# Optimization experiments

Measured on AMD Instinct MI355X. Metric: run time of the kernel, lower is better.

## Reference

```python
import jax, jax.numpy as jnp
from jax import lax
import numpy as np

D_MODEL = 2048
BATCH = 4
SEQ = 4096
DEPTH = 2

HEAD_DIM = 128
EPS = 1e-6
A_HEADS = 8
A_KV_HEADS = 2
A_GROUP = A_HEADS // A_KV_HEADS
A_WINDOW = 128
A_BLOCK = 128
B_HEADS = 4
GRID_W = 64
NB_ROWS_MAX = 8
NB_COLS = 16
C_HEADS = 4
C_Q_RANK = 512
C_KV_RANK = 256
C_NOPE = 128
C_ROPE = 64
C_V = 128
C_BLOCK = 128
ROPE_THETA = 10000.0
A_Q = A_HEADS * HEAD_DIM
A_KV = A_KV_HEADS * HEAD_DIM
B_W = B_HEADS * HEAD_DIM
C_OUT = C_HEADS * C_V
D_MIX = A_Q + B_W + C_OUT
IN_SPLITS = (A_Q, A_KV, A_KV, B_W, B_W, B_W, C_Q_RANK, C_KV_RANK, C_ROPE)
D_IN = A_Q + 2 * A_KV + 3 * B_W + C_Q_RANK + C_KV_RANK + C_ROPE
PEER_HEADS = 8
PEER_KEYS = 128
PEER_EXPERTS = PEER_KEYS * PEER_KEYS
PEER_KEY_DIM = 128
PEER_TOPK = 16
PEER_CHUNK = 128


def rms_norm(x, g):
    xf = x.astype(jnp.float32)
    y = xf * lax.rsqrt(jnp.mean(xf * xf, axis=-1, keepdims=True) + EPS)
    return (y * g.astype(jnp.float32)).astype(x.dtype)


def alibi_slopes(n):
    return jnp.asarray([2.0 ** (-8.0 * (h + 1) / n) for h in range(n)], dtype=jnp.float32)


def apply_rope(x):
    s_len, d = x.shape[1], x.shape[-1]
    half = d // 2
    inv = ROPE_THETA ** (-jnp.arange(half, dtype=jnp.float32) / half)
    ang = jnp.arange(s_len, dtype=jnp.float32)[:, None] * inv[None, :]
    cos = jnp.cos(ang)[None, :, None, :]
    sin = jnp.sin(ang)[None, :, None, :]
    x1 = x[..., :half].astype(jnp.float32)
    x2 = x[..., half:].astype(jnp.float32)
    return jnp.concatenate([x1 * cos - x2 * sin, x1 * sin + x2 * cos], axis=-1).astype(x.dtype)


def window_gqa_attention(q, k, v, sink):
    bsz, s_len = q.shape[0], q.shape[1]
    nb = s_len // A_BLOCK
    qb = q.reshape(bsz, nb, A_BLOCK, A_KV_HEADS, A_GROUP, HEAD_DIM)

    def band(t):
        tb = t.reshape(bsz, nb, A_BLOCK, A_KV_HEADS, HEAD_DIM)
        tp = jnp.pad(tb, ((0, 0), (1, 1), (0, 0), (0, 0), (0, 0)))
        return jnp.concatenate([tp[:, :-2], tp[:, 1:-1], tp[:, 2:]], axis=2)

    kb, vb = band(k), band(v)
    s = jnp.einsum('bnqkgd,bnskd->bnkgqs', qb, kb).astype(jnp.float32) * (HEAD_DIM ** -0.5)
    blk = jnp.arange(nb)[:, None, None] * A_BLOCK
    q_pos = blk + jnp.arange(A_BLOCK)[None, :, None]
    k_pos = blk + jnp.arange(3 * A_BLOCK)[None, None, :] - A_BLOCK
    dist = jnp.abs(q_pos - k_pos)
    valid = (dist <= A_WINDOW) & (k_pos >= 0) & (k_pos < s_len)
    slopes = alibi_slopes(A_HEADS).reshape(A_KV_HEADS, A_GROUP)
    s = s - slopes[None, None, :, :, None, None] * dist[None, :, None, None].astype(jnp.float32)
    s = jnp.where(valid[None, :, None, None], s, -jnp.inf)
    sk = sink.astype(jnp.float32).reshape(A_KV_HEADS, A_GROUP)[None, None, :, :, None, None]
    m = jnp.maximum(jnp.max(s, axis=-1, keepdims=True), sk)
    p = jnp.exp(s - m)
    p = p / (jnp.sum(p, axis=-1, keepdims=True) + jnp.exp(sk - m))
    o = jnp.einsum('bnkgqs,bnskd->bnqkgd', p.astype(v.dtype), vb)
    return o.reshape(bsz, s_len, A_Q)


def neighbourhood_attention(q, k, v, rel_bias):
    bsz, s_len = q.shape[0], q.shape[1]
    rows = s_len // GRID_W
    kr = min(NB_ROWS_MAX, rows)
    qg = jnp.moveaxis(q.reshape(bsz, rows, GRID_W, B_HEADS, HEAD_DIM), 1, 0)
    kg = k.reshape(bsz, rows, GRID_W, B_HEADS, HEAD_DIM)
    vg = v.reshape(bsz, rows, GRID_W, B_HEADS, HEAD_DIM)
    col = jnp.arange(GRID_W)
    c_start = jnp.clip(col - NB_COLS // 2, 0, GRID_W - NB_COLS)
    col_ok = (col[None, :] >= c_start[:, None]) & (col[None, :] < c_start[:, None] + NB_COLS)
    dc_idx = jnp.clip(col[None, :] - col[:, None] + NB_COLS - 1, 0, 2 * NB_COLS - 2)
    scale = HEAD_DIM ** -0.5

    def one_row(args):
        r, q_r = args
        r_start = jnp.clip(r - kr // 2, 0, rows - kr)
        k_r = lax.dynamic_slice_in_dim(kg, r_start, kr, axis=1)
        v_r = lax.dynamic_slice_in_dim(vg, r_start, kr, axis=1)
        dr_idx = r_start + jnp.arange(kr) - r + NB_ROWS_MAX - 1
        bias = rel_bias[:, dr_idx[None, :, None], dc_idx[:, None, :]].astype(jnp.float32)
        bias = jnp.where(col_ok[None, :, None, :], bias, -jnp.inf)
        s = jnp.einsum('bqhd,brkhd->bhqrk', q_r, k_r).astype(jnp.float32) * scale + bias[None]
        p = jax.nn.softmax(s.reshape(bsz, B_HEADS, GRID_W, kr * GRID_W), axis=-1)
        p = p.reshape(bsz, B_HEADS, GRID_W, kr, GRID_W).astype(v_r.dtype)
        return jnp.einsum('bhqrk,brkhd->bqhd', p, v_r)

    o = lax.map(one_row, (jnp.arange(rows), qg))
    return jnp.moveaxis(o, 0, 1).reshape(bsz, s_len, B_W)


def mla_attention(c_q, c_kv, k_rope, g_cq, g_ckv, w_uq, w_ukv):
    bsz, s_len = c_q.shape[0], c_q.shape[1]
    q = (rms_norm(c_q, g_cq) @ w_uq).reshape(bsz, s_len, C_HEADS, C_NOPE + C_ROPE)
    q_nope = q[..., :C_NOPE]
    q_pe = apply_rope(q[..., C_NOPE:])
    kv = (rms_norm(c_kv, g_ckv) @ w_ukv).reshape(bsz, s_len, C_HEADS, C_NOPE + C_V)
    k_nope = kv[..., :C_NOPE]
    v = kv[..., C_NOPE:]
    k_pe = apply_rope(k_rope[:, :, None, :])[:, :, 0]
    nb = s_len // C_BLOCK
    scale = (C_NOPE + C_ROPE) ** -0.5

    def to_blocks(t):
        return jnp.moveaxis(t.reshape(bsz, nb, C_BLOCK, *t.shape[2:]), 1, 0)

    def one_block(args):
        qn, qp = args
        s = (jnp.einsum('bqhd,bkhd->bhqk', qn, k_nope)
             + jnp.einsum('bqhd,bkd->bhqk', qp, k_pe)).astype(jnp.float32) * scale
        p = jax.nn.softmax(s, axis=-1).astype(v.dtype)
        return jnp.einsum('bhqk,bkhd->bqhd', p, v)

    o = lax.map(one_block, (to_blocks(q_nope), to_blocks(q_pe)))
    return jnp.moveaxis(o, 0, 1).reshape(bsz, s_len, C_OUT)


def hybrid_mixer(xn, w_in, a_sink, b_rel_bias, c_q_norm, c_kv_norm, c_w_uq, c_w_ukv, out_norm, w_o):
    bsz, s_len, _ = xn.shape
    h = xn @ w_in
    cuts = [int(c) for c in np.cumsum(IN_SPLITS)[:-1]]
    qa, ka, va, qb, kb, vb, cq, ckv, kr = jnp.split(h, cuts, axis=-1)
    o_a = window_gqa_attention(qa.reshape(bsz, s_len, A_HEADS, HEAD_DIM),
                               ka.reshape(bsz, s_len, A_KV_HEADS, HEAD_DIM),
                               va.reshape(bsz, s_len, A_KV_HEADS, HEAD_DIM), a_sink)
    o_b = neighbourhood_attention(qb.reshape(bsz, s_len, B_HEADS, HEAD_DIM),
                                  kb.reshape(bsz, s_len, B_HEADS, HEAD_DIM),
                                  vb.reshape(bsz, s_len, B_HEADS, HEAD_DIM), b_rel_bias)
    o_c = mla_attention(cq, ckv, kr, c_q_norm, c_kv_norm, c_w_uq, c_w_ukv)
    o = jnp.concatenate([rms_norm(o_a, out_norm[:A_Q]),
                         rms_norm(o_b, out_norm[A_Q:A_Q + B_W]),
                         rms_norm(o_c, out_norm[A_Q + B_W:])], axis=-1)
    return o @ w_o


def peer_ffn(x, w_q, sub_keys, u, vv):
    bsz, s_len, d = x.shape
    q = (x @ w_q).reshape(bsz, s_len, PEER_HEADS, 2, PEER_KEY_DIM // 2).astype(jnp.float32)
    s = jnp.einsum('bshcd,cnd->bshcn', q, sub_keys.astype(jnp.float32))
    top_s, top_i = lax.top_k(s, PEER_TOPK)
    cand_s = (top_s[..., 0, :, None] + top_s[..., 1, None, :]).reshape(bsz, s_len, PEER_HEADS, PEER_TOPK * PEER_TOPK)
    cand_i = (top_i[..., 0, :, None] * PEER_KEYS + top_i[..., 1, None, :]).reshape(bsz, s_len, PEER_HEADS, PEER_TOPK * PEER_TOPK)
    best_s, best_j = lax.top_k(cand_s, PEER_TOPK)
    idx = jnp.take_along_axis(cand_i, best_j, axis=-1)
    g = jax.nn.softmax(best_s, axis=-1).astype(x.dtype)
    n_tok = bsz * s_len
    n_sel = PEER_HEADS * PEER_TOPK
    xc = x.reshape(n_tok // PEER_CHUNK, PEER_CHUNK, d)
    ic = idx.reshape(n_tok // PEER_CHUNK, PEER_CHUNK, n_sel)
    gc = g.reshape(n_tok // PEER_CHUNK, PEER_CHUNK, n_sel)

    def chunk(args):
        xt, it, gt = args
        a = jnp.einsum('td,tkd->tk', xt, u[it])
        hsel = jax.nn.gelu(a) * gt
        return jnp.einsum('tk,tkd->td', hsel, vv[it])

    y = lax.map(chunk, (xc, ic, gc))
    return y.reshape(bsz, s_len, d)


def setup_inputs(seed: int = 0) -> dict:
    key = jax.random.key(seed)
    ks = jax.random.split(key, 17)
    f32 = jnp.float32

    def nrm(k, shape, scale):
        return jax.random.normal(k, shape, f32) * scale

    def gain(k, shape):
        return 1.0 + 0.05 * jax.random.normal(k, shape, f32)

    return {
        'x': nrm(ks[0], (BATCH, SEQ, D_MODEL), 1.0),
        'ln1': gain(ks[1], (DEPTH, D_MODEL)),
        'w_in': nrm(ks[2], (DEPTH, D_MODEL, D_IN), D_MODEL ** -0.5),
        'a_sink': nrm(ks[3], (DEPTH, A_HEADS), 1.0),
        'b_rel_bias': nrm(ks[4], (DEPTH, B_HEADS, 2 * NB_ROWS_MAX - 1, 2 * NB_COLS - 1), 0.5),
        'c_q_norm': gain(ks[5], (DEPTH, C_Q_RANK)),
        'c_kv_norm': gain(ks[6], (DEPTH, C_KV_RANK)),
        'c_w_uq': nrm(ks[7], (DEPTH, C_Q_RANK, C_HEADS * (C_NOPE + C_ROPE)), C_Q_RANK ** -0.5),
        'c_w_ukv': nrm(ks[8], (DEPTH, C_KV_RANK, C_HEADS * (C_NOPE + C_V)), C_KV_RANK ** -0.5),
        'out_norm': gain(ks[9], (DEPTH, D_MIX)),
        'w_o': nrm(ks[10], (DEPTH, D_MIX, D_MODEL), D_MIX ** -0.5),
        'ln2': gain(ks[11], (DEPTH, D_MODEL)),
        'peer_w_q': nrm(ks[12], (DEPTH, D_MODEL, PEER_HEADS * PEER_KEY_DIM), D_MODEL ** -0.5),
        'peer_sub_keys': nrm(ks[13], (DEPTH, 2, PEER_KEYS, PEER_KEY_DIM // 2), (PEER_KEY_DIM // 2) ** -0.5),
        'peer_u': nrm(ks[14], (DEPTH, PEER_EXPERTS, D_MODEL), D_MODEL ** -0.5),
        'peer_v': nrm(ks[15], (DEPTH, PEER_EXPERTS, D_MODEL), PEER_TOPK ** -0.5),
        'final_norm': gain(ks[16], (D_MODEL,)),
    }


def reference(x, ln1, w_in, a_sink, b_rel_bias, c_q_norm, c_kv_norm, c_w_uq, c_w_ukv, out_norm, w_o,
              ln2, peer_w_q, peer_sub_keys, peer_u, peer_v, final_norm):
    for l in range(DEPTH):
        x = x + hybrid_mixer(rms_norm(x, ln1[l]), w_in[l], a_sink[l], b_rel_bias[l], c_q_norm[l],
                             c_kv_norm[l], c_w_uq[l], c_w_ukv[l], out_norm[l], w_o[l])
        x = x + peer_ffn(rms_norm(x, ln2[l]), peer_w_q[l], peer_sub_keys[l], peer_u[l], peer_v[l])
    return rms_norm(x, final_norm)
```

## Files before the change

kernel.hip:

```cpp
#include <hip/hip_runtime.h>
#include <hip/hip_cooperative_groups.h>
#include <cstdio>
namespace cg = cooperative_groups;

#ifndef MEGA
#define MEGA 1
#endif

#define DI __device__ __forceinline__
typedef unsigned short u16;
typedef unsigned int u32;
using bf16x8 = __attribute__((ext_vector_type(8))) short;
using f32x16 = __attribute__((ext_vector_type(16))) float;
typedef __bf16 bf16x2_t __attribute__((ext_vector_type(2)));
typedef float float2_t __attribute__((ext_vector_type(2)));
typedef unsigned int u32x4 __attribute__((ext_vector_type(4)));
typedef unsigned int u32x2 __attribute__((ext_vector_type(2)));

constexpr int T = 16384, SEQ = 4096, DM = 2048, HLD = 4096;
constexpr int NTHR = 512, NWAVE = 8;
constexpr int NEXP = 16384;
constexpr float EPS = 1e-6f;
constexpr float LOG2E = 1.4426950408889634f;
constexpr float QSCALE_AB = 0.08838834764831845f * LOG2E;
// ... 74 lines not shown
  u += 0x7fffu + ((u >> 16) & 1u);
  return (u16)(u >> 16);
}
DI u32 pack2bf(float a, float b) {
  float2_t f = {a, b};
  bf16x2_t r = __builtin_convertvector(f, bf16x2_t);
  return __builtin_bit_cast(u32, r);
}
DI float bf_lo(u32 w) { return __uint_as_float(w << 16); }
DI float bf_hi(u32 w) { return __uint_as_float(w & 0xffff0000u); }
DI int crow(int r, int h) { return (r & 3) + 8 * (r >> 2) + 4 * h; }
DI float wave_sum(float v) {
#pragma unroll
  for (int o = 32; o >= 1; o >>= 1) v += __shfl_xor(v, o);
  return v;
}
DI float ssq8(u32x4 w) {
  float s = 0.f, a;
  a = bf_lo(w.x); s += a * a; a = bf_hi(w.x); s += a * a;
  a = bf_lo(w.y); s += a * a; a = bf_hi(w.y); s += a * a;
  a = bf_lo(w.z); s += a * a; a = bf_hi(w.z); s += a * a;
  a = bf_lo(w.w); s += a * a; a = bf_hi(w.w); s += a * a;
  return s;
}
DI bool gemm_tile_map(int it, int MT, int NT, int& mt, int& nt) {
  const int b = obid(), x = b & 7, nb = gridDim.x >> 3;
  const int li = it * nb + (b >> 3);
  const int nrn = (NT + 7) >> 3, nrect = (MT >> 3) * nrn;
  const int q = x + 8 * (li >> 6);
  if (q >= nrect) { mt = -1; nt = 0; return false; }
  const int in = li & 63;
  mt = (q / nrn) * 8 + (in >> 3);
  nt = (q % nrn) * 8 + (in & 7);
  return nt < NT;
}

constexpr int GM = 256, GN = 256;
DI u32x4 scale8(u32x4 w, float sc) {
  w.x = pack2bf(bf_lo(w.x) * sc, bf_hi(w.x) * sc);
  w.y = pack2bf(bf_lo(w.y) * sc, bf_hi(w.y) * sc);
  w.z = pack2bf(bf_lo(w.z) * sc, bf_hi(w.z) * sc);
  w.w = pack2bf(bf_lo(w.w) * sc, bf_hi(w.w) * sc);
  return w;
}
template <bool ROWNORM, bool CONV = false, bool ASCALE = false>
DI void gemm_mainloop(const u16* __restrict__ Ag, int lda, const u16* __restrict__ Bg, int ldb, int K, char* smem,
                      f32x16 (&acc)[4][2], const float4* __restrict__ csrc = nullptr, u16* __restrict__ cdst = nullptr,
                      float cscale = 1.f) {
  u16* sbase = (u16*)smem;
  float* sRow = (float*)(smem + GEMM_SROW_OFF);
  const int tid = otid(), lane = tid & 63, wid = tid >> 6;
  const int wm = wid >> 2, wn = wid & 3, hh = lane >> 5, l31 = lane & 31;
  const int lr = tid >> 3, lc = (tid & 7) * 8;
#pragma unroll
  for (int i = 0; i < 4; ++i)
#pragma unroll
    for (int j = 0; j < 2; ++j)
#pragma unroll
      for (int r = 0; r < 16; ++r) acc[i][j][r] = 0.f;
  u32x4 ra[4], rb[4];
  float ssq[4] = {0.f, 0.f, 0.f, 0.f};
  const u16* ap = Ag + (size_t)lr * lda + lc;
  const u16* bp = Bg + (size_t)lr * ldb + lc;
#pragma unroll
  for (int i = 0; i < 4; ++i) {
    ra[i] = *(const u32x4*)(ap + (size_t)(64 * i) * lda);
    rb[i] = *(const u32x4*)(bp + (size_t)(64 * i) * ldb);
  }
  __syncthreads();
#pragma unroll
  for (int i = 0; i < 4; ++i) {
    if (ASCALE) ra[i] = scale8(ra[i], sRow[(lr + 64 * i) * 4 + 0]);
    *(u32x4*)(sbase + (lr + 64 * i) * LDT + lc) = ra[i];
    *(u32x4*)(sbase + (256 + lr + 64 * i) * LDT + lc) = rb[i];
    if (ROWNORM) ssq[i] += ssq8(ra[i]);
  }
  __syncthreads();
  const int nk = K >> 6;
#pragma unroll 1
  for (int kt = 0; kt < nk; ++kt) {
    const int cur = kt & 1;
    const bool more = (kt + 1 < nk);
    const int kn = more ? kt + 1 : kt;
    float4 cv;
    if (CONV) cv = csrc[(size_t)kt * NTHR + tid];
#pragma unroll
    for (int i = 0; i < 4; ++i) {
      ra[i] = *(const u32x4*)(ap + (size_t)(64 * i) * lda + kn * 64);
      rb[i] = *(const u32x4*)(bp + (size_t)(64 * i) * ldb + kn * 64);
    }
    const u16* a_s = sbase + cur * GEMM_STAGE + (wm * 128 + l31) * LDT + hh * 8;
    const u16* b_s = sbase + cur * GEMM_STAGE + (256 + wn * 64 + l31) * LDT + hh * 8;
#pragma unroll
    for (int ks = 0; ks < 4; ++ks) {
      const bf16x8 b0 = *(const bf16x8*)(b_s + ks * 16);
      const bf16x8 b1 = *(const bf16x8*)(b_s + 32 * LDT + ks * 16);
      bf16x8 a0[4];
#pragma unroll
      for (int i = 0; i < 4; ++i) a0[i] = *(const bf16x8*)(a_s + i * 32 * LDT + ks * 16);
      __builtin_amdgcn_s_setprio(1);
#pragma unroll
      for (int i = 0; i < 4; ++i) {
        acc[i][0] = MFMA32(a0[i], b0, acc[i][0]);
        acc[i][1] = MFMA32(a0[i], b1, acc[i][1]);
      }
      __builtin_amdgcn_s_setprio(0);
    }
    {
      u16* w = sbase + (cur ^ 1) * GEMM_STAGE;
      const int g = (kn < 16) ? 0 : (kn < 24 ? 1 : 2);
#pragma unroll
      for (int i = 0; i < 4; ++i) {
        if (ASCALE) ra[i] = scale8(ra[i], sRow[(lr + 64 * i) * 4 + g]);
        *(u32x4*)(w + (lr + 64 * i) * LDT + lc) = ra[i];
        *(u32x4*)(w + (256 + lr + 64 * i) * LDT + lc) = rb[i];
        if (ROWNORM) ssq[i] += more ? ssq8(ra[i]) : 0.f;
      }
    }
    if (CONV) {
      u32 w4 = 0;
      w4 = __builtin_amdgcn_cvt_scalef32_pk_fp4_f32(w4, cv.x * cscale, cv.y * cscale, 1.0f, 0);
      w4 = __builtin_amdgcn_cvt_scalef32_pk_fp4_f32(w4, cv.z * cscale, cv.w * cscale, 1.0f, 1);
      cdst[(size_t)kt * NTHR + tid] = (u16)w4;
    }
    __syncthreads();
  }
  if (ROWNORM) {
#pragma unroll
    for (int i = 0; i < 4; ++i) {
      float s = ssq[i];
      s += __shfl_xor(s, 1);
      s += __shfl_xor(s, 2);
      s += __shfl_xor(s, 4);
      if ((tid & 7) == 0) sRow[lr + 64 * i] = rsqrtf(s / (float)K + EPS);
    }
    __syncthreads();
  }
}

DI void conv_transpose_all(const Params& p, char* smem) {
  const int lane = otid() & 63, wid = otid() >> 6;
  float* s = (float*)smem + wid * (64 * 65);
  constexpr int T0 = 32 * 61, T1 = T0 + 32 * 32, T2 = T1 + 32 * 16, T3 = T2 + 8 * 12, T4 = T3 + 4 * 16;
  for (int f = obid() * NWAVE + wid; f < 2 * T4; f += gridDim.x * NWAVE) {
    const int L = f / T4, r = f % T4;
    const float* W; const float* g; u16* Wt; int K, N, tile;
    if (r < T0)      { W = p.w_in + (size_t)L * 2048 * 3904; g = p.ln1 + L * 2048;   Wt = p.wt_in() + (size_t)L * HLD * 2048;   K = 2048; N = 3904; tile = r; }
    else if (r < T1) { W = p.wo + (size_t)L * 2048 * 2048;   g = p.onorm + L * 2048; Wt = p.wt_o() + (size_t)L * 2048 * 2048;   K = 2048; N = 2048; tile = r - T0; }
    else if (r < T2) { W = p.pwq + (size_t)L * 2048 * 1024;  g = p.ln2 + L * 2048;   Wt = p.wt_pq() + (size_t)L * 1024 * 2048;  K = 2048; N = 1024; tile = r - T1; }
    else if (r < T3) { W = p.wuq + (size_t)L * 512 * 768;    g = p.cqn + L * 512;    Wt = p.wt_uq() + (size_t)L * 768 * 512;    K = 512;  N = 768;  tile = r - T2; }
    else             { W = p.wukv + (size_t)L * 256 * 1024;  g = p.ckvn + L * 256;   Wt = p.wt_ukv() + (size_t)L * 1024 * 256;  K = 256;  N = 1024; tile = r - T3; }
    const int ntn = N / 64;
    const int k0 = (tile / ntn) * 64, n0 = (tile % ntn) * 64;
#pragma unroll
    for (int kb = 0; kb < 64; kb += 32) {
      float tv[32];
#pragma unroll
      for (int kk = 0; kk < 32; ++kk) tv[kk] = W[(size_t)(k0 + kb + kk) * N + n0 + lane];
#pragma unroll
      for (int kk = 0; kk < 32; ++kk) s[(kb + kk) * 65 + lane] = tv[kk] * g[k0 + kb + kk];
    }
    __builtin_amdgcn_fence(__ATOMIC_RELEASE, "wavefront");
    __builtin_amdgcn_wave_barrier();
    __builtin_amdgcn_fence(__ATOMIC_ACQUIRE, "wavefront");
#pragma unroll 8
    for (int nn = 0; nn < 64; ++nn) Wt[(size_t)(n0 + nn) * K + k0 + lane] = f2bf(s[lane * 65 + nn]);
    __builtin_amdgcn_fence(__ATOMIC_RELEASE, "wavefront");
    __builtin_amdgcn_wave_barrier();
    __builtin_amdgcn_fence(__ATOMIC_ACQUIRE, "wavefront");
  }
}
DI void conv_flat(const float* __restrict__ src, u16* __restrict__ dst, size_t n4) {
  for (size_t i0 = (size_t)obid() * (NTHR * 8) + otid(); i0 < n4; i0 += (size_t)gridDim.x * (NTHR * 8)) {
    float4 v[8];
#pragma unroll
    for (int j = 0; j < 8; ++j) {
      const size_t i = i0 + (size_t)j * NTHR;
      v[j] = (i < n4) ? ((const float4*)src)[i] : float4{0.f, 0.f, 0.f, 0.f};
    }
#pragma unroll
    for (int j = 0; j < 8; ++j) {
      const size_t i = i0 + (size_t)j * NTHR;
      if (i < n4) {
        u32x2 w = {pack2bf(v[j].x, v[j].y), pack2bf(v[j].z, v[j].w)};
        ((u32x2*)dst)[i] = w;
      }
    }
  }
}
DI void conv_fp4(const float* __restrict__ src, unsigned char* __restrict__ dst, size_t n8, float sc) {
  for (size_t i = (size_t)obid() * NTHR + otid(); i < n8; i += (size_t)gridDim.x * NTHR) {
    const float4 a = ((const float4*)src)[i * 2 + 0], b = ((const float4*)src)[i * 2 + 1];
    u32 w = 0;
    w = __builtin_amdgcn_cvt_scalef32_pk_fp4_f32(w, a.x * sc, a.y * sc, 1.0f, 0);
    w = __builtin_amdgcn_cvt_scalef32_pk_fp4_f32(w, a.z * sc, a.w * sc, 1.0f, 1);
    w = __builtin_amdgcn_cvt_scalef32_pk_fp4_f32(w, b.x * sc, b.y * sc, 1.0f, 2);
    w = __builtin_amdgcn_cvt_scalef32_pk_fp4_f32(w, b.z * sc, b.w * sc, 1.0f, 3);
    ((u32*)dst)[i] = w;
  }
}
DI void phase_prologue(const Params& p, char* smem) {
  __syncthreads();
  conv_transpose_all(p, smem);
  for (int L = 0; L < 2; ++L) {
    u16* pad = p.wt_in() + (size_t)L * HLD * 2048 + (size_t)3904 * 2048;
    for (int i = obid() * NTHR + otid(); i < 192 * 2048 / 8; i += gridDim.x * NTHR) ((u32x4*)pad)[i] = u32x4{0, 0, 0, 0};
  }
  for (int i = obid() * NTHR + otid(); i < 2 * 256 * 128; i += gridDim.x * NTHR) {
    const int L = i >> 15, n = (i >> 7) & 255, k = i & 127;
    const int c = n >> 7, kin = k - 64 * c;
    const float v = (kin >= 0 && kin < 64) ? p.pkeys[((size_t)(L * 2 + c) * 128 + (n & 127)) * 64 + kin] : 0.f;
    p.keys_b()[i] = f2bf(v);
  }
  conv_flat(p.x, p.xb(), (size_t)T * 2048 / 4);
  for (int i = obid() * NTHR + otid(); i < SEQ * 32; i += gridDim.x * NTHR) {
    const int pos = i >> 5, f = i & 31;
    const float inv = powf(10000.0f, -(float)f / 32.0f);
    const float ang = (float)pos * inv;
    p.ropeC()[i] = cosf(ang);
    p.ropeS()[i] = sinf(ang);
  }
}

#define EPI_IDS                                                                                     \
  const int etid = otid();                                                                          \
  const int lane = etid & 63, wid = etid >> 6, wm = wid >> 2, wn = wid & 3, hh = lane >> 5, l31 = lane & 31;

DI void phase_gemm1(const Params& p, int L, char* smem) {
  const u16* Wt = p.wt_in() + (size_t)L * HLD * 2048;
  const float* sRow = (const float*)(smem + GEMM_SROW_OFF);
  for (int it = 0;; ++it) {
    int mt, nt;
    if (!gemm_tile_map(it, 64, 16, mt, nt)) { if (mt < 0) break; continue; }
    f32x16 acc[4][2];
    const int tile_id = mt * 16 + nt;
    const bool isv = tile_id >= 512;
    const float4* csrc = (const float4*)((isv ? p.pv : p.pu) + (size_t)L * NEXP * 2048) + (size_t)(tile_id & 511) * 32 * NTHR;
    u16* cdst = (u16*)((isv ? p.vb() : p.ub()) + (size_t)L * NEXP * 1024) + (size_t)(tile_id & 511) * 32 * NTHR;
    gemm_mainloop<true, true>(p.xb() + (size_t)mt * GM * 2048, 2048, Wt + (size_t)nt * GN * 2048, 2048, 2048, smem, acc, csrc, cdst,
                              isv ? V_SCALE : U_SCALE);
    EPI_IDS
    const int nt128 = nt * 2 + (wn >> 1), wn1 = wn & 1;
    const int m0 = mt * GM, b = m0 >> 12, s0 = m0 & 4095;
    if (nt128 >= 30) {
      if (nt128 == 30 && wn1 == 0) {
#pragma unroll
        for (int i = 0; i < 4; ++i)
#pragma unroll
          for (int r = 0; r < 16; ++r) {
            const int rl = wm * 128 + i * 32 + crow(r, hh);
            const float rs = sRow[rl];
            const float x1 = acc[i][0][r] * rs, x2 = acc[i][1][r] * rs;
            const int pos = s0 + rl;
            const float c = p.ropeC()[pos * 32 + l31], sn = p.ropeS()[pos * 32 + l31];
            const u16 o1 = f2bf(x1 * c - x2 * sn), o2 = f2bf(x1 * sn + x2 * c);
#pragma unroll
            for (int hd = 0; hd < 4; ++hd) {
              u16* kr = p.kmla() + ((size_t)(b * 4 + hd) * 4096 + pos) * 192 + 128;
              kr[l31] = o1;
              kr[32 + l31] = o2;
            }
            if ((r & 3) == 3) __builtin_amdgcn_sched_barrier(0);
          }
      }
    } else if (nt128 == 10 || nt128 == 11 || (nt128 >= 20 && nt128 < 24)) {
      u16* vt;
      int nh, hd;
      if (nt128 < 12) { vt = p.vtA(); nh = 2; hd = nt128 - 10; } else { vt = p.vtB(); nh = 4; hd = nt128 - 20; }
#pragma unroll
      for (int i = 0; i < 4; ++i)
#pragma unroll
        for (int j = 0; j < 2; ++j)
#pragma unroll
          for (int g4 = 0; g4 < 4; ++g4) {
            const int rl0 = wm * 128 + i * 32 + 8 * g4 + 4 * hh;
            const int d = wn1 * 64 + j * 32 + l31;
            const float v0 = acc[i][j][4 * g4 + 0] * sRow[rl0 + 0], v1 = acc[i][j][4 * g4 + 1] * sRow[rl0 + 1];
            const float v2 = acc[i][j][4 * g4 + 2] * sRow[rl0 + 2], v3 = acc[i][j][4 * g4 + 3] * sRow[rl0 + 3];
            u32x2 w = {pack2bf(v0, v1), pack2bf(v2, v3)};
            *(u32x2*)(vt + ((size_t)(b * nh + hd) * 128 + d) * 4096 + s0 + rl0) = w;
          }
    } else {
      const float sc = (nt128 < 8 || (nt128 >= 12 && nt128 < 16)) ? QSCALE_AB : 1.f;
#pragma unroll
      for (int i = 0; i < 4; ++i)
#pragma unroll
        for (int j = 0; j < 2; ++j)
#pragma unroll
          for (int r = 0; r < 16; ++r) {
            const int rl = wm * 128 + i * 32 + crow(r, hh);
            p.h()[(size_t)(m0 + rl) * HLD + nt128 * 128 + wn1 * 64 + j * 32 + l31] = f2bf(acc[i][j][r] * sRow[rl] * sc);
          }
    }
  }
}

DI void tile_upq(const Params& p, int L, int tile, char* smem) {
  const float* sRow = (const float*)(smem + GEMM_SROW_OFF);
  const int mt = tile / 3, nt = tile % 3;
  f32x16 acc[4][2];
  gemm_mainloop<true>(p.h() + (size_t)mt * GM * HLD + 3072, HLD, p.wt_uq() + (size_t)L * 768 * 512 + (size_t)nt * GN * 512, 512, 512,
                      smem, acc);
  EPI_IDS
  const int m0 = mt * GM, b = m0 >> 12, s0 = m0 & 4095;
  const int nb64 = nt * 4 + wn;
  const int head = nb64 / 3, part = nb64 % 3;
#pragma unroll
  for (int i = 0; i < 4; ++i)
#pragma unroll
    for (int j = 0; j < 2; ++j)
#pragma unroll
      for (int r = 0; r < 16; ++r) {
        const int rl = wm * 128 + i * 32 + crow(r, hh);
        const int pos = s0 + rl;
        p.qmla()[((size_t)(b * 4 + head) * 4096 + pos) * 192 + part * 64 + j * 32 + l31] = f2bf(acc[i][j][r] * sRow[rl] * QSCALE_C);
      }
}

DI void tile_upkv(const Params& p, int L, int tile, char* smem) {
  const float* sRow = (const float*)(smem + GEMM_SROW_OFF);
  const int mt = tile >> 2, nt = tile & 3;
  f32x16 acc[4][2];
  gemm_mainloop<true>(p.h() + (size_t)mt * GM * HLD + 3584, HLD, p.wt_ukv() + (size_t)L * 1024 * 256 + (size_t)nt * GN * 256, 256, 256,
                      smem, acc);
  EPI_IDS
  const int nt128 = nt * 2 + (wn >> 1), wn1 = wn & 1;
  const int m0 = mt * GM, b = m0 >> 12, s0 = m0 & 4095;
  const int head = nt128 >> 1;
  if (nt128 & 1) {
#pragma unroll
    for (int i = 0; i < 4; ++i)
#pragma unroll
      for (int j = 0; j < 2; ++j)
#pragma unroll
        for (int g4 = 0; g4 < 4; ++g4) {
          const int rl0 = wm * 128 + i * 32 + 8 * g4 + 4 * hh;
          const int d = wn1 * 64 + j * 32 + l31;
          const float v0 = acc[i][j][4 * g4 + 0] * sRow[rl0 + 0], v1 = acc[i][j][4 * g4 + 1] * sRow[rl0 + 1];
          const float v2 = acc[i][j][4 * g4 + 2] * sRow[rl0 + 2], v3 = acc[i][j][4 * g4 + 3] * sRow[rl0 + 3];
          u32x2 w = {pack2bf(v0, v1), pack2bf(v2, v3)};
          *(u32x2*)(p.vtC() + ((size_t)(b * 4 + head) * 128 + d) * 4096 + s0 + rl0) = w;
        }
  } else {
#pragma unroll
    for (int i = 0; i < 4; ++i)
#pragma unroll
      for (int j = 0; j < 2; ++j)
#pragma unroll
        for (int r = 0; r < 16; ++r) {
          const int rl = wm * 128 + i * 32 + crow(r, hh);
          const int pos = s0 + rl;
          p.kmla()[((size_t)(b * 4 + head) * 4096 + pos) * 192 + wn1 * 64 + j * 32 + l31] = f2bf(acc[i][j][r] * sRow[rl]);
        }
  }
}

DI void phase_gemm_o(const Params& p, int L, char* smem) {
  const u16* Wt = p.wt_o() + (size_t)L * 2048 * 2048;
  const float* xin = (L == 0) ? p.x : p.xres();
  for (int it = 0;; ++it) {
    int mt, nt;
    if (!gemm_tile_map(it, 64, 8, mt, nt)) { if (mt < 0) break; continue; }
    f32x16 acc[4][2];
    {
      float* sRow = (float*)(smem + GEMM_SROW_OFF);
      const int t = otid();
      __syncthreads();
      if (t < 256) {
        const float4* sp = (const float4*)(p.ssqh() + (size_t)(mt * GM + t) * 16);
        const float4 a0 = sp[0], a1 = sp[1], b0 = sp[2], c0 = sp[3];
        sRow[t * 4 + 0] = rsqrtf((a0.x + a0.y + a0.z + a0.w + a1.x + a1.y + a1.z + a1.w) * (1.f / 1024.f) + EPS);
        sRow[t * 4 + 1] = rsqrtf((b0.x + b0.y + b0.z + b0.w) * (1.f / 512.f) + EPS);
        sRow[t * 4 + 2] = rsqrtf((c0.x + c0.y + c0.z + c0.w) * (1.f / 512.f) + EPS);
      }
    }
    gemm_mainloop<false, false, true>(p.o() + (size_t)mt * GM * 2048, 2048, Wt + (size_t)nt * GN * 2048, 2048, 2048, smem, acc);
    EPI_IDS
#pragma unroll
    for (int i = 0; i < 4; ++i)
#pragma unroll
      for (int j = 0; j < 2; ++j)
#pragma unroll
        for (int r = 0; r < 16; ++r) {
          const size_t off = (size_t)(mt * GM + wm * 128 + i * 32 + crow(r, hh)) * 2048 + nt * GN + wn * 64 + j * 32 + l31;
          const float v = xin[off] + acc[i][j][r];
          p.xres()[off] = v;
          p.xb()[off] = f2bf(v);
        }
  }
}

DI void phase_gemm_pq(const Params& p, int L, char* smem) {
  const u16* Wt = p.wt_pq() + (size_t)L * 1024 * 2048;
  const float* sRow = (const float*)(smem + GEMM_SROW_OFF);
  for (int tile = obid(); tile < 64 * 4; tile += gridDim.x) {
    const int mt = tile >> 2, nt = tile & 3;
    f32x16 acc[4][2];
    gemm_mainloop<true>(p.xb() + (size_t)mt * GM * 2048, 2048, Wt + (size_t)nt * GN * 2048, 2048, 2048, smem, acc);
    EPI_IDS
#pragma unroll
    for (int i = 0; i < 4; ++i)
#pragma unroll
      for (int j = 0; j < 2; ++j)
#pragma unroll
        for (int r = 0; r < 16; ++r) {
          const int rl = wm * 128 + i * 32 + crow(r, hh);
          p.pq()[(size_t)(mt * GM + rl) * 1024 + nt * GN + wn * 64 + j * 32 + l31] = f2bf(acc[i][j][r] * sRow[rl]);
        }
  }
}

DI void phase_gemm_scores(const Params& p, int L, char* smem) {
  for (int mt = obid(); mt < 512; mt += gridDim.x) {
    f32x16 acc[4][2];
    gemm_mainloop<false>(p.pq() + (size_t)mt * GM * 128, 128, p.keys_b() + (size_t)L * 256 * 128, 128, 128, smem, acc);
    EPI_IDS
#pragma unroll
    for (int i = 0; i < 4; ++i)
#pragma unroll
      for (int j = 0; j < 2; ++j)
#pragma unroll
        for (int r = 0; r < 16; ++r) {
          const int rl = wm * 128 + i * 32 + crow(r, hh);
          p.scores()[(size_t)(mt * GM + rl) * 256 + wn * 64 + j * 32 + l31] = acc[i][j][r];
        }
  }
}

template <int DQK, int MODE>
DI void attn_block(char* smem, const u16* __restrict__ Q, int ldq, const u16* __restrict__ Kb, int ldk,
                   const u16* __restrict__ Vt, int t0, int t1, int qpos0, float slope2, float sink2,
                   const float* __restrict__ biasTbl, u16* __restrict__ Oout, float* __restrict__ ssq_out,
                   const float* __restrict__ ropeCS = nullptr) {
  constexpr int LDK = DQK + 8;
  constexpr int NCH = DQK / 8;
  constexpr int KCH = NCH / 8;
  constexpr int NKS = DQK / 16;
  constexpr int STG = 64 * LDK + 128 * 68;
  u16* sbase = (u16*)smem;
  float* sBias = (float*)(sbase + 2 * STG);
  const int tid = otid(), lane = tid & 63, wid = tid >> 6, hh = lane >> 5, l31 = lane & 31;

  __syncthreads();
  if (MODE == 1) {
    for (int i = tid; i < 465; i += NTHR) sBias[i] = biasTbl[i] * LOG2E;
  }
  bf16x8 qf[NKS];
  {
    const u16* qrow = Q + (size_t)(wid * 32 + l31) * ldq + hh * 8;
#pragma unroll
    for (int ks = 0; ks < NKS; ++ks) qf[ks] = *(const bf16x8*)(qrow + ks * 16);
  }
  if (MODE == 2) {
    const int pos = qpos0 + wid * 32 + l31;
#pragma unroll
    for (int k2 = 0; k2 < 2; ++k2) {
      const float* cp = ropeCS + (size_t)pos * 32 + k2 * 16 + 8 * hh;
      const float* sp = ropeCS + (size_t)SEQ * 32 + (size_t)pos * 32 + k2 * 16 + 8 * hh;
#pragma unroll
      for (int j = 0; j < 8; ++j) {
        const float c = cp[j], sn = sp[j];
        const float x1 = __uint_as_float(((u32)(u16)qf[NKS - 4 + k2][j]) << 16);
        const float x2 = __uint_as_float(((u32)(u16)qf[NKS - 2 + k2][j]) << 16);
        qf[NKS - 4 + k2][j] = (short)f2bf(x1 * c - x2 * sn);
        qf[NKS - 2 + k2][j] = (short)f2bf(x1 * sn + x2 * c);
      }
    }
  }
  float m_run = (MODE == 0) ? sink2 : -1e30f;
  float l_run = (MODE == 0 && hh == 0) ? 1.f : 0.f;
  f32x16 oacc[4];
#pragma unroll
  for (int d = 0; d < 4; ++d)
#pragma unroll
    for (int r = 0; r < 16; ++r) oacc[d][r] = 0.f;

  const int widu = __builtin_amdgcn_readfirstlane(wid);
  const int qw0 = qpos0 + widu * 32;
  const int qpos = qw0 + l31;
  const int rq = (qpos0 >> 6) + (widu >> 1);
  const int rsq = min(max(rq - 4, 0), 56);
  const int cq = (wid & 1) * 32 + l31;
  const int cs = min(max(cq - 8, 0), 48);

  u32x4 rk[KCH], rv[2];
#define ATTN_LOAD_TILE(TT)                                                              \
  {                                                                                     \
    _Pragma("unroll") for (int i = 0; i < KCH; ++i) {                                   \
      const int c = tid + NTHR * i;                                                     \
      const int rr = c / NCH, cc = c % NCH;                                             \
      rk[i] = *(const u32x4*)(Kb + (size_t)((TT) * 64 + rr) * ldk + cc * 8);            \
    }                                                                                   \
    _Pragma("unroll") for (int i = 0; i < 2; ++i) {                                     \
      const int c = tid + NTHR * i;                                                     \
      const int d = c >> 3, part = c & 7;                                               \
      rv[i] = *(const u32x4*)(Vt + (size_t)d * 4096 + (TT) * 64 + part * 8);            \
    }                                                                                   \
  }
#define ATTN_STORE_TILE(STAGE)                                                          \
  {                                                                                     \
    u16* sKw = sbase + (STAGE) * STG;                                                   \
    u16* sVw = sKw + 64 * LDK;                                                          \
    _Pragma("unroll") for (int i = 0; i < KCH; ++i) {                                   \
      const int c = tid + NTHR * i;                                                     \
      const int rr = c / NCH, cc = c % NCH;                                             \
      *(u32x4*)(sKw + rr * LDK + cc * 8) = rk[i];                                       \
    }                                                                                   \
    _Pragma("unroll") for (int i = 0; i < 2; ++i) {                                     \
      const int c = tid + NTHR * i;                                                     \
      const int d = c >> 3, part = c & 7;                                               \
      *(u32x2*)(sVw + d * 68 + part * 8) = u32x2{rv[i].x, rv[i].y};                     \
      *(u32x2*)(sVw + d * 68 + part * 8 + 4) = u32x2{rv[i].z, rv[i].w};                 \
    }                                                                                   \
  }
  ATTN_LOAD_TILE(t0)
  ATTN_STORE_TILE(0)
  __syncthreads();
#pragma unroll 1
  for (int t = t0; t < t1; ++t) {
    const int cur = (t - t0) & 1;
    {
      const int tn = (t + 1 < t1) ? t + 1 : t;
      ATTN_LOAD_TILE(tn)
    }
    const u16* sK = sbase + cur * STG;
    const u16* sV = sK + 64 * LDK;
    bool relevant = true;
    if (MODE == 0) relevant = (t * 64 <= qw0 + 31 + 128) && (t * 64 + 63 >= qw0 - 128);
    if (MODE == 1) relevant = (t >= rsq) && (t < rsq + 8);
    if (relevant) {
      f32x16 sacc[2];
#pragma unroll
      for (int tt = 0; tt < 2; ++tt) {
#pragma unroll
        for (int r = 0; r < 16; ++r) sacc[tt][r] = 0.f;
        const u16* kp = sK + (tt * 32 + l31) * LDK + hh * 8;
#pragma unroll
        for (int ks = 0; ks < NKS; ++ks) {
          bf16x8 kf = *(const bf16x8*)(kp + ks * 16);
          sacc[tt] = MFMA32(kf, qf[ks], sacc[tt]);
        }
      }
      float mx = -INFINITY;
      const int drow = min(max(t - rq + 7, 0), 14) * 31;
#pragma unroll
      for (int tt = 0; tt < 2; ++tt)
#pragma unroll
        for (int r = 0; r < 16; ++r) {
          float sv = sacc[tt][r];
          const int kl = tt * 32 + crow(r, hh);
          if (MODE == 0) {
            const int kpos = t * 64 + kl;
            int dist = qpos - kpos;
            dist = dist < 0 ? -dist : dist;
            sv = (dist <= 128) ? (sv - slope2 * (float)dist) : -INFINITY;
          } else if (MODE == 1) {
            const bool ok = ((unsigned)(kl - cs) < 16u);
            const int dc = min(max(kl - cq + 15, 0), 30);
            sv = ok ? (sv + sBias[drow + dc]) : -INFINITY;
          }
          sacc[tt][r] = sv;
          mx = fmaxf(mx, sv);
        }
      mx = fmaxf(mx, __shfl_xor(mx, 32));
      const float mn = fmaxf(m_run, mx);
      const float alpha = __builtin_amdgcn_exp2f(m_run - mn);
      m_run = mn;
      if (__builtin_amdgcn_ballot_w64(alpha != 1.f) != 0ull) {
#pragma unroll
        for (int d = 0; d < 4; ++d)
#pragma unroll
          for (int r = 0; r < 16; ++r) oacc[d][r] *= alpha;
      }
      float ps = 0.f;
#pragma unroll
      for (int tt = 0; tt < 2; ++tt) {
#pragma unroll
        for (int r = 0; r < 16; ++r) {
          const float pv = __builtin_amdgcn_exp2f(sacc[tt][r] - mn);
          sacc[tt][r] = pv;
          ps += pv;
        }
#pragma unroll
        for (int s2 = 0; s2 < 2; ++s2) {
          u32x4 w;
          w.x = pack2bf(sacc[tt][8 * s2 + 0], sacc[tt][8 * s2 + 1]);
          w.y = pack2bf(sacc[tt][8 * s2 + 2], sacc[tt][8 * s2 + 3]);
          w.z = pack2bf(sacc[tt][8 * s2 + 4], sacc[tt][8 * s2 + 5]);
          w.w = pack2bf(sacc[tt][8 * s2 + 6], sacc[tt][8 * s2 + 7]);
          const bf16x8 pf = __builtin_bit_cast(bf16x8, w);
#pragma unroll
          for (int dt = 0; dt < 4; ++dt) {
            const u16* vp = sV + (dt * 32 + l31) * 68 + 4 * hh;
            const u32x2 lo = *(const u32x2*)(vp + tt * 32 + s2 * 16);
            const u32x2 hi = *(const u32x2*)(vp + tt * 32 + s2 * 16 + 8);
            u32x4 wv = {lo.x, lo.y, hi.x, hi.y};
            oacc[dt] = MFMA32(__builtin_bit_cast(bf16x8, wv), pf, oacc[dt]);
          }
        }
      }
      l_run = l_run * alpha + ps;
    }
    ATTN_STORE_TILE(cur ^ 1)
    __syncthreads();
  }
  const float lt = l_run + __shfl_xor(l_run, 32);
  const float inv = 1.f / lt;
  float sq = 0.f;
  u16* orow = Oout + (size_t)(wid * 32 + l31) * 2048;
#pragma unroll
  for (int dt = 0; dt < 4; ++dt)
#pragma unroll
    for (int g4 = 0; g4 < 4; ++g4) {
      const float v0 = oacc[dt][4 * g4 + 0] * inv, v1 = oacc[dt][4 * g4 + 1] * inv;
      const float v2 = oacc[dt][4 * g4 + 2] * inv, v3 = oacc[dt][4 * g4 + 3] * inv;
      sq += v0 * v0 + v1 * v1 + v2 * v2 + v3 * v3;
      u32x2 w = {pack2bf(v0, v1), pack2bf(v2, v3)};
      *(u32x2*)(orow + dt * 32 + 8 * g4 + 4 * hh) = w;
    }
  sq += __shfl_xor(sq, 32);
  if (hh == 0) ssq_out[(size_t)(wid * 32 + l31) * 16] = sq;
}

DI void phase_mix(const Params& p, int L, char* smem) {
  for (int w = obid(); w < 256; w += gridDim.x) {
    const int b = w >> 6, rem = w & 63, rg = rem >> 2, hb = rem & 3;
    const int r0 = rg * 4;
    const int t0 = min(max(r0 - 4, 0), 56), t1 = min(max(r0 - 1, 0), 56) + 8;
    const size_t tok0 = (size_t)b * 4096 + r0 * 64;
    attn_block<128, 1>(smem, p.h() + tok0 * HLD + 1536 + hb * 128, HLD, p.h() + (size_t)b * 4096 * HLD + 2048 + hb * 128, HLD,
                       p.vtB() + (size_t)(b * 4 + hb) * 128 * 4096, t0, t1, r0 * 64, 0.f, 0.f,
                       p.b_rel + (size_t)L * 4 * 465 + hb * 465, p.o() + tok0 * 2048 + 1024 + hb * 128, p.ssqh() + tok0 * 16 + 8 + hb);
  }
  for (int ww = obid(); ww < 512; ww += gridDim.x) {
    const int b = ww >> 7, rem = ww & 127, sb = rem >> 3, hq = rem & 7;
    const int t0 = max(0, 4 * sb - 2), t1 = min(64, 4 * sb + 6);
    const size_t tok0 = (size_t)b * 4096 + sb * 256;
    const float slope2 = exp2f(-(float)(hq + 1)) * LOG2E;
    const float sink2 = p.a_sink[L * 8 + hq] * LOG2E;
    attn_block<128, 0>(smem, p.h() + tok0 * HLD + hq * 128, HLD, p.h() + (size_t)b * 4096 * HLD + 1024 + (hq >> 2) * 128, HLD,
                       p.vtA() + (size_t)(b * 2 + (hq >> 2)) * 128 * 4096, t0, t1, sb * 256, slope2, sink2, nullptr,
                       p.o() + tok0 * 2048 + hq * 128, p.ssqh() + tok0 * 16 + hq);
  }
  for (int w = (obid() + 64) % gridDim.x; w < 192; w += gridDim.x) tile_upq(p, L, w, smem);
  for (int w = obid(); w < 256; w += gridDim.x) tile_upkv(p, L, w, smem);
}

DI void phase_mla(const Params& p, char* smem) {
  const int nbx = gridDim.x >> 3;
  for (int li = obid() >> 3; li < 32; li += nbx) {
    const int pair = (obid() & 7) * 2 + (li >> 4), nq = li & 15;
    const int b = pair >> 2, hc = pair & 3;
    const size_t tok0 = (size_t)b * 4096 + nq * 256;
    attn_block<192, 2>(smem, p.qmla() + ((size_t)(b * 4 + hc) * 4096 + nq * 256) * 192, 192, p.kmla() + (size_t)(b * 4 + hc) * 4096 * 192, 192,
                       p.vtC() + (size_t)(b * 4 + hc) * 128 * 4096, 0, 64, nq * 256, 0.f, 0.f, nullptr,
                       p.o() + tok0 * 2048 + 1536 + hc * 128, p.ssqh() + tok0 * 16 + 12 + hc, p.ropeC());
  }
}

DI void phase_onorm(const Params& p) {
  const int lane = otid() & 63, wid = otid() >> 6;
  for (int row = obid() * NWAVE + wid; row < T; row += gridDim.x * NWAVE) {
    const float4* sp = (const float4*)(p.ssqh() + (size_t)row * 16);
    const float4 a0 = sp[0], a1 = sp[1], b0 = sp[2], c0 = sp[3];
    const float rA = rsqrtf((a0.x + a0.y + a0.z + a0.w + a1.x + a1.y + a1.z + a1.w) * (1.f / 1024.f) + EPS);
    const float rB = rsqrtf((b0.x + b0.y + b0.z + b0.w) * (1.f / 512.f) + EPS);
    const float rC = rsqrtf((c0.x + c0.y + c0.z + c0.w) * (1.f / 512.f) + EPS);
#pragma unroll
    for (int j = 0; j < 4; ++j) {
      const float sc = (j < 2) ? rA : (j == 2 ? rB : rC);
      const size_t off = (size_t)row * 2048 + j * 512 + lane * 8;
      u32x4 w = *(const u32x4*)(p.o() + off);
      w.x = pack2bf(bf_lo(w.x) * sc, bf_hi(w.x) * sc);
      w.y = pack2bf(bf_lo(w.y) * sc, bf_hi(w.y) * sc);
      w.z = pack2bf(bf_lo(w.z) * sc, bf_hi(w.z) * sc);
      w.w = pack2bf(bf_lo(w.w) * sc, bf_hi(w.w) * sc);
      *(u32x4*)(p.on() + off) = w;
    }
  }
}

DI u32 ordkey(float s) {
  const u32 u = __float_as_uint(s);
  return u ^ ((u >> 31) ? 0xFFFFFFFFu : 0x80000000u);
}
DI float unord(u32 k) {
  const u32 u = (k & 0x80000000u) ? (k ^ 0x80000000u) : ~k;
  return __uint_as_float(u);
}
DI void insert16(u32 (&Ls)[16], u32 key) {
#pragma unroll
  for (int q = 0; q < 16; ++q) {
    const u32 hi = max(Ls[q], key);
    key = min(Ls[q], key);
    Ls[q] = hi;
  }
}

DI void phase_select(const Params& p, int L, char* smem) {
  float* sS = (float*)smem;
  u32* sTop = (u32*)(smem + 256 * 132 * 4);
  const int tid = otid(), lane = tid & 63, wid = tid >> 6, hh = lane >> 5, l31 = lane & 31;
  const int rt = wid >> 1, c = wid & 1;
  const u16* kb = p.keys_b() + (size_t)L * 256 * 128;
  for (int it = obid(); it < 1024; it += gridDim.x) {
    f32x16 sc[4];
    {
      const u16* qrow = p.pq() + ((size_t)it * 128 + rt * 32 + l31) * 128 + c * 64 + hh * 8;
      bf16x8 qa[4];
#pragma unroll
      for (int ks = 0; ks < 4; ++ks) qa[ks] = *(const bf16x8*)(qrow + ks * 16);
#pragma unroll
      for (int ct = 0; ct < 4; ++ct) {
#pragma unroll
        for (int r = 0; r < 16; ++r) sc[ct][r] = 0.f;
        const u16* krow = kb + (size_t)(c * 128 + ct * 32 + l31) * 128 + c * 64 + hh * 8;
#pragma unroll
        for (int ks = 0; ks < 4; ++ks) {
          const bf16x8 kf = *(const bf16x8*)(krow + ks * 16);
          sc[ct] = MFMA32(qa[ks], kf, sc[ct]);
        }
      }
    }
    __syncthreads();
#pragma unroll
    for (int ct = 0; ct < 4; ++ct)
#pragma unroll
      for (int r = 0; r < 16; ++r) sS[((rt * 32 + crow(r, hh)) * 2 + c) * 132 + ct * 32 + l31] = sc[ct][r];
    __syncthreads();
    {
      const int combo = tid >> 1, half = tid & 1;
      u32 Ls[16];
#pragma unroll
      for (int q = 0; q < 16; ++q) Ls[q] = 0u;
      const float* sp = sS + combo * 132 + half * 64;
      for (int n4 = 0; n4 < 16; ++n4) {
        const int n4r = (n4 + half * 8) & 15;
        const float4 v = *(const float4*)(sp + n4r * 4);
        const int nb = half * 64 + n4r * 4;
        insert16(Ls, (ordkey(v.x) & ~0x7Fu) | (u32)(127 - (nb + 0)));
        insert16(Ls, (ordkey(v.y) & ~0x7Fu) | (u32)(127 - (nb + 1)));
        insert16(Ls, (ordkey(v.z) & ~0x7Fu) | (u32)(127 - (nb + 2)));
        insert16(Ls, (ordkey(v.w) & ~0x7Fu) | (u32)(127 - (nb + 3)));
      }
      u32 Ms[16];
#pragma unroll
      for (int q = 0; q < 16; ++q) {
        const u32 other = (u32)__shfl_xor((int)Ls[15 - q], 1);
        Ms[q] = max(Ls[q], other);
      }
#pragma unroll
      for (int span = 8; span >= 1; span >>= 1)
#pragma unroll
        for (int q = 0; q < 16; ++q)
// ... 403 lines not shown
```

Measured before the change: 3.795 ms.

## Use lazy softmax rescaling with threshold and fold running max into score init

Attention now seeds score accumulators with the negative running max and only rescales the output accumulator when the tile max exceeds the current max by a threshold, or on the first tile. This removes the per-tile subtract and the frequent rescale of the accumulator. The prologue weight conversion loops are also simplified into plain strided loops with less manual batching. The risk is that exp2 inputs can reach up to the threshold, which could affect range in bf16 packing, and the simpler conversion loops may lose memory-level parallelism.

```diff
diff --git a/kernel.hip b/kernel.hip
--- a/kernel.hip
+++ b/kernel.hip
@@ -250,14 +250,8 @@
     else             { W = p.wukv + (size_t)L * 256 * 1024;  g = p.ckvn + L * 256;   Wt = p.wt_ukv() + (size_t)L * 1024 * 256;  K = 256;  N = 1024; tile = r - T3; }
     const int ntn = N / 64;
     const int k0 = (tile / ntn) * 64, n0 = (tile % ntn) * 64;
-#pragma unroll
-    for (int kb = 0; kb < 64; kb += 32) {
-      float tv[32];
-#pragma unroll
-      for (int kk = 0; kk < 32; ++kk) tv[kk] = W[(size_t)(k0 + kb + kk) * N + n0 + lane];
-#pragma unroll
-      for (int kk = 0; kk < 32; ++kk) s[(kb + kk) * 65 + lane] = tv[kk] * g[k0 + kb + kk];
-    }
+#pragma unroll 8
+    for (int kk = 0; kk < 64; ++kk) s[kk * 65 + lane] = W[(size_t)(k0 + kk) * N + n0 + lane] * g[k0 + kk];
     __builtin_amdgcn_fence(__ATOMIC_RELEASE, "wavefront");
     __builtin_amdgcn_wave_barrier();
     __builtin_amdgcn_fence(__ATOMIC_ACQUIRE, "wavefront");
@@ -269,21 +263,10 @@
   }
 }
 DI void conv_flat(const float* __restrict__ src, u16* __restrict__ dst, size_t n4) {
-  for (size_t i0 = (size_t)obid() * (NTHR * 8) + otid(); i0 < n4; i0 += (size_t)gridDim.x * (NTHR * 8)) {
-    float4 v[8];
-#pragma unroll
-    for (int j = 0; j < 8; ++j) {
-      const size_t i = i0 + (size_t)j * NTHR;
-      v[j] = (i < n4) ? ((const float4*)src)[i] : float4{0.f, 0.f, 0.f, 0.f};
-    }
-#pragma unroll
-    for (int j = 0; j < 8; ++j) {
-      const size_t i = i0 + (size_t)j * NTHR;
-      if (i < n4) {
-        u32x2 w = {pack2bf(v[j].x, v[j].y), pack2bf(v[j].z, v[j].w)};
-        ((u32x2*)dst)[i] = w;
-      }
-    }
+  for (size_t i = (size_t)obid() * NTHR + otid(); i < n4; i += (size_t)gridDim.x * NTHR) {
+    float4 v = ((const float4*)src)[i];
+    u32x2 w = {pack2bf(v.x, v.y), pack2bf(v.z, v.w)};
+    ((u32x2*)dst)[i] = w;
   }
 }
 DI void conv_fp4(const float* __restrict__ src, unsigned char* __restrict__ dst, size_t n8, float sc) {
@@ -565,8 +548,10 @@
       }
     }
   }
-  float m_run = (MODE == 0) ? sink2 : -1e30f;
+  constexpr float SM_THR = 6.f;
+  float m_run = (MODE == 0) ? sink2 : 0.f;
   float l_run = (MODE == 0 && hh == 0) ? 1.f : 0.f;
+  bool first = true;
   f32x16 oacc[4];
 #pragma unroll
   for (int d = 0; d < 4; ++d)
@@ -631,7 +616,7 @@
 #pragma unroll
       for (int tt = 0; tt < 2; ++tt) {
 #pragma unroll
-        for (int r = 0; r < 16; ++r) sacc[tt][r] = 0.f;
+        for (int r = 0; r < 16; ++r) sacc[tt][r] = -m_run;
         const u16* kp = sK + (tt * 32 + l31) * LDK + hh * 8;
 #pragma unroll
         for (int ks = 0; ks < NKS; ++ks) {
@@ -661,21 +646,28 @@
           mx = fmaxf(mx, sv);
         }
       mx = fmaxf(mx, __shfl_xor(mx, 32));
-      const float mn = fmaxf(m_run, mx);
-      const float alpha = __builtin_amdgcn_exp2f(m_run - mn);
-      m_run = mn;
-      if (__builtin_amdgcn_ballot_w64(alpha != 1.f) != 0ull) {
+      if (__builtin_amdgcn_ballot_w64(first || (mx > SM_THR)) != 0ull) {
+        float delta = fmaxf(mx, 0.f);
+        if (first && MODE != 0) delta = (mx > -INFINITY) ? mx : 0.f;
+        m_run += delta;
+        const float alpha = __builtin_amdgcn_exp2f(-delta);
+        l_run *= alpha;
 #pragma unroll
         for (int d = 0; d < 4; ++d)
 #pragma unroll
           for (int r = 0; r < 16; ++r) oacc[d][r] *= alpha;
+#pragma unroll
+        for (int tt = 0; tt < 2; ++tt)
+#pragma unroll
+          for (int r = 0; r < 16; ++r) sacc[tt][r] -= delta;
+        first = false;
       }
       float ps = 0.f;
 #pragma unroll
       for (int tt = 0; tt < 2; ++tt) {
 #pragma unroll
         for (int r = 0; r < 16; ++r) {
-          const float pv = __builtin_amdgcn_exp2f(sacc[tt][r] - mn);
+          const float pv = __builtin_amdgcn_exp2f(sacc[tt][r]);
           sacc[tt][r] = pv;
           ps += pv;
         }
@@ -697,7 +689,7 @@
           }
         }
       }
-      l_run = l_run * alpha + ps;
+      l_run += ps;
     }
     ATTN_STORE_TILE(cur ^ 1)
     __syncthreads();
```

New measurement: 3.775 ms. About the same (-0.5%).
